# Kernel optimization log

Measured on AMD Instinct MI355X. Metric: run time of the kernel, lower is better.

## Reference

```python
"""Two-layer hybrid streaming encoder trunk, one inference step serving two request groups that share all weights.

Each layer:
  x += W_out( concat[ RG-LRU group (512), short gated conv group (256), chunked spatial-gating MLP group (256) ] )
       where all groups read slices of ONE combined input projection of RMSNorm(x)
  x += CrossAttn_4heads( RMSNorm(x), memory K/V )
  x += ConvFFN( RMSNorm(x) )   (gated MLP, causal depthwise conv width 3 on the gate branch)
Final RMSNorm.

Inputs:
  x_prompt (BATCH, SEQ, D_MODEL), x_sample (DEC_BATCH, DEC_SEQ, D_MODEL), mem_prompt (BATCH, 256, D_MODEL)
  cache_mem_k, cache_mem_v (DEPTH, DEC_BATCH, 256, 4, 256)
  state_conv_a (DEPTH, DEC_BATCH, 3, 512)     last 3 pre-conv rows of the RG-LRU branch
  state_h_a    (DEPTH, DEC_BATCH, 512)        RG-LRU hidden state
  state_conv_b (DEPTH, DEC_BATCH, 2, 256)     last 2 rows of C*(W_in x) of the short-conv mixer
  state_conv_ffn (DEPTH, DEC_BATCH, 2, D_FF)  last 2 up-projected gate rows of the ConvFFN
  followed by the weights.
Output tuple:
  (y_prompt (BATCH, SEQ, D_MODEL), y_sample (DEC_BATCH, DEC_SEQ, D_MODEL),
   new_conv_a_prompt (DEPTH, BATCH, 3, 512), new_h_a_prompt (DEPTH, BATCH, 512),
   new_conv_b_prompt (DEPTH, BATCH, 2, 256), new_conv_ffn_prompt (DEPTH, BATCH, 2, D_FF),
   new_mem_k_prompt, new_mem_v_prompt (DEPTH, BATCH, 256, 4, 256),
   new_conv_a_sample (DEPTH, DEC_BATCH, 3, 512), new_h_a_sample (DEPTH, DEC_BATCH, 512),
   new_conv_b_sample (DEPTH, DEC_BATCH, 2, 256), new_conv_ffn_sample (DEPTH, DEC_BATCH, 2, D_FF),
   new_v_chunk_sample (DEPTH, DEC_BATCH, DEC_SEQ, 256))
"""
import jax, jax.numpy as jnp
from jax import lax

D_MODEL = 1024
BATCH = 8
SEQ = 4096
DEPTH = 2
DEC_BATCH = 8
DEC_SEQ = 32

D_MIX = D_MODEL
A_WIDTH = D_MIX // 2
A_HEADS = 8
A_HD = A_WIDTH // A_HEADS
A_CONV = 4
RG_C = 8.0
B_WIDTH = D_MIX // 4
B_CONV = 3
C_WIDTH = D_MIX // 4
C_HEADS = 4
C_HD = C_WIDTH // C_HEADS
MLP_CHUNK = 128
N_MEM = 256
X_HEADS = 4
X_HD = D_MODEL // X_HEADS
D_FF = ((8 * D_MODEL // 3 + 127) // 128) * 128
FFN_CONV = 3
EPS = 1e-6
IN_COLS = 2 * A_WIDTH + 3 * B_WIDTH + 2 * C_WIDTH
SPLITS = (A_WIDTH, 2 * A_WIDTH, 2 * A_WIDTH + B_WIDTH, 2 * A_WIDTH + 2 * B_WIDTH,
          2 * A_WIDTH + 3 * B_WIDTH, 2 * A_WIDTH + 3 * B_WIDTH + C_WIDTH)


def rms_norm(x, g):
    x32 = x.astype(jnp.float32)
    y = x32 * lax.rsqrt(jnp.mean(x32 * x32, axis=-1, keepdims=True) + EPS)
    return (y * g.astype(jnp.float32)).astype(x.dtype)


def group_rms_norm(x, g):
    bsz, t, _ = x.shape
    xg = x.reshape(bsz, t, C_HEADS, C_HD).astype(jnp.float32)
    y = xg * lax.rsqrt(jnp.mean(xg * xg, axis=-1, keepdims=True) + EPS)
    return (y.reshape(bsz, t, C_WIDTH) * g.astype(jnp.float32)).astype(x.dtype)


def causal_dwconv(x, prev, w):
    width = w.shape[0]
    t = x.shape[1]
    xp = jnp.concatenate([prev.astype(x.dtype), x], axis=1)
    y = xp[:, 0:t] * w[0]
    for k in range(1, width):
        y = y + xp[:, k:k + t] * w[k]
    return y, xp[:, t:]


def rg_lru(x, h0, w_r, b_r, w_i, b_i, lam):
    bsz, t, _ = x.shape
    f32 = jnp.float32
    x32 = x.astype(f32)
    xh = x32.reshape(bsz, t, A_HEADS, A_HD)
    r = jax.nn.sigmoid(jnp.einsum('bthi,hij->bthj', xh, w_r.astype(f32)).reshape(bsz, t, A_WIDTH) + b_r.astype(f32))
    gi = jax.nn.sigmoid(jnp.einsum('bthi,hij->bthj', xh, w_i.astype(f32)).reshape(bsz, t, A_WIDTH) + b_i.astype(f32))
    log_a = -RG_C * r * jax.nn.softplus(-lam.astype(f32))
    a = jnp.exp(log_a)
    b = jnp.sqrt(-jnp.expm1(2.0 * log_a)) * (gi * x32)
    b = b.at[:, 0].add(a[:, 0] * h0.astype(f32))

    def combine(left, right):
        a_l, b_l = left
        a_r, b_rr = right
        return a_l * a_r, a_r * b_l + b_rr

    _, h = lax.associative_scan(combine, (a, b), axis=1)
    return h.astype(x.dtype), h[:, -1].astype(x.dtype)


def chunk_spatial_gate(u, v, w_s, b_s):
    bsz, t, _ = v.shape
    L = min(t, MLP_CHUNK)
    n = t // L
    mask = jnp.tril(jnp.ones((L, L), dtype=bool))
    w = jnp.where(mask, w_s[:, :L, :L], 0)
    vc = v.reshape(bsz, n, L, C_HEADS, C_HD)
    bias = jnp.transpose(b_s[:, :L])[None, None, :, :, None]
    mixed = jnp.einsum('hts,bnshc->bnthc', w, vc) + bias
    return u * mixed.reshape(bsz, t, C_WIDTH)


def memory_kv(mem, w_k, w_v):
    bsz, m, _ = mem.shape
    k = (mem @ w_k).reshape(bsz, m, X_HEADS, X_HD)
    v = (mem @ w_v).reshape(bsz, m, X_HEADS, X_HD)
    return k, v


def cross_attend(xn, k, v, w_q, w_o):
    bsz, t, _ = xn.shape
    f32 = jnp.float32
    q = (xn @ w_q).reshape(bsz, t, X_HEADS, X_HD)
    s = jnp.einsum('bthd,bmhd->bhtm', q.astype(f32), k.astype(f32)) * (X_HD ** -0.5)
    p = jax.nn.softmax(s, axis=-1)
    o = jnp.einsum('bhtm,bmhd->bthd', p, v.astype(f32)).astype(xn.dtype)
    return o.reshape(bsz, t, D_MODEL) @ w_o


def trunk_layer(x, mem_k, mem_v, conv_a_prev, h_prev, conv_b_prev, ffn_prev, lp):
    xn = rms_norm(x, lp['g_mix'])
    z = xn @ lp['w_in']
    xa, ga, xb, gb, gc, uc, vc = jnp.split(z, SPLITS, axis=-1)
    xa, conv_a_new = causal_dwconv(xa, conv_a_prev, lp['conv_a_w'])
    xa = xa + lp['conv_a_b']
    ha, h_new = rg_lru(xa, h_prev, lp['w_rg'], lp['b_rg'], lp['w_ig'], lp['b_ig'], lp['lam'])
    y_a = jax.nn.gelu(ga) * ha
    zb, conv_b_new = causal_dwconv(gc * xb, conv_b_prev, lp['conv_b_w'])
    y_b = gb * zb
    uc = jax.nn.gelu(uc)
    vc = group_rms_norm(jax.nn.gelu(vc), lp['g_v'])
    y_c = chunk_spatial_gate(uc, vc, lp['w_s'], lp['b_s'])
    x = x + jnp.concatenate([y_a, y_b, y_c], axis=-1) @ lp['w_out']
    x = x + cross_attend(rms_norm(x, lp['g_x']), mem_k, mem_v, lp['w_q'], lp['w_o'])
    gu = rms_norm(x, lp['g_ffn']) @ lp['w_up']
    g, u = jnp.split(gu, 2, axis=-1)
    g, ffn_new = causal_dwconv(g, ffn_prev, lp['conv_f_w'])
    x = x + (jax.nn.silu(g) * u) @ lp['w_down']
    return x, conv_a_new, h_new, conv_b_new, ffn_new, vc


def setup_inputs(seed: int = 0) -> dict:
    key = jax.random.key(seed)
    ks = iter(jax.random.split(key, 40))

    def nrm(shape, scale):
        return jax.random.normal(next(ks), shape, jnp.float32) * scale

    def gain(shape):
        return 1.0 + nrm(shape, 0.05)

    u = jax.random.uniform(next(ks), (DEPTH, A_WIDTH), jnp.float32, minval=0.9, maxval=0.999)
    a_base = u ** (1.0 / RG_C)
    lam = jnp.log(a_base) - jnp.log1p(-a_base)
    return {
        "x_prompt": nrm((BATCH, SEQ, D_MODEL), 1.0),
        "x_sample": nrm((DEC_BATCH, DEC_SEQ, D_MODEL), 1.0),
        "mem_prompt": nrm((BATCH, N_MEM, D_MODEL), 1.0),
        "cache_mem_k": nrm((DEPTH, DEC_BATCH, N_MEM, X_HEADS, X_HD), 1.0),
        "cache_mem_v": nrm((DEPTH, DEC_BATCH, N_MEM, X_HEADS, X_HD), 1.0),
        "state_conv_a": nrm((DEPTH, DEC_BATCH, A_CONV - 1, A_WIDTH), 1.0),
        "state_h_a": nrm((DEPTH, DEC_BATCH, A_WIDTH), 0.5),
        "state_conv_b": nrm((DEPTH, DEC_BATCH, B_CONV - 1, B_WIDTH), 1.0),
        "state_conv_ffn": nrm((DEPTH, DEC_BATCH, FFN_CONV - 1, D_FF), 1.0),
        "g_mix": gain((DEPTH, D_MODEL)),
        "w_in": nrm((DEPTH, D_MODEL, IN_COLS), D_MODEL ** -0.5),
        "conv_a_w": nrm((DEPTH, A_CONV, A_WIDTH), A_CONV ** -0.5),
        "conv_a_b": nrm((DEPTH, A_WIDTH), 0.02),
        "w_rg": nrm((DEPTH, A_HEADS, A_HD, A_HD), A_HD ** -0.5),
        "b_rg": nrm((DEPTH, A_WIDTH), 0.02),
        "w_ig": nrm((DEPTH, A_HEADS, A_HD, A_HD), A_HD ** -0.5),
        "b_ig": nrm((DEPTH, A_WIDTH), 0.02),
        "lam": lam,
        "conv_b_w": nrm((DEPTH, B_CONV, B_WIDTH), B_CONV ** -0.5),
        "g_v": gain((DEPTH, C_WIDTH)),
        "w_s": nrm((DEPTH, C_HEADS, MLP_CHUNK, MLP_CHUNK), 0.5 * MLP_CHUNK ** -0.5),
        "b_s": 1.0 + nrm((DEPTH, C_HEADS, MLP_CHUNK), 0.1),
        "w_out": nrm((DEPTH, D_MIX, D_MODEL), D_MIX ** -0.5),
        "g_x": gain((DEPTH, D_MODEL)),
        "w_q": nrm((DEPTH, D_MODEL, D_MODEL), D_MODEL ** -0.5),
        "w_k": nrm((DEPTH, D_MODEL, D_MODEL), D_MODEL ** -0.5),
        "w_v": nrm((DEPTH, D_MODEL, D_MODEL), D_MODEL ** -0.5),
        "w_o": nrm((DEPTH, D_MODEL, D_MODEL), D_MODEL ** -0.5),
        "g_ffn": gain((DEPTH, D_MODEL)),
        "w_up": nrm((DEPTH, D_MODEL, 2 * D_FF), D_MODEL ** -0.5),
        "conv_f_w": nrm((DEPTH, FFN_CONV, D_FF), FFN_CONV ** -0.5),
        "w_down": nrm((DEPTH, D_FF, D_MODEL), D_FF ** -0.5),
        "g_final": gain((D_MODEL,)),
    }


def reference(x_prompt, x_sample, mem_prompt, cache_mem_k, cache_mem_v, state_conv_a, state_h_a,
              state_conv_b, state_conv_ffn, g_mix, w_in, conv_a_w, conv_a_b, w_rg, b_rg, w_ig, b_ig,
              lam, conv_b_w, g_v, w_s, b_s, w_out, g_x, w_q, w_k, w_v, w_o, g_ffn, w_up, conv_f_w,
              w_down, g_final):
    bp = x_prompt.shape[0]
    xp, xs = x_prompt, x_sample
    p_ca, p_h, p_cb, p_cf, p_mk, p_mv = [], [], [], [], [], []
    s_ca, s_h, s_cb, s_cf, s_vc = [], [], [], [], []
    for l in range(DEPTH):
        lp = dict(g_mix=g_mix[l], w_in=w_in[l], conv_a_w=conv_a_w[l], conv_a_b=conv_a_b[l],
                  w_rg=w_rg[l], b_rg=b_rg[l], w_ig=w_ig[l], b_ig=b_ig[l], lam=lam[l],
                  conv_b_w=conv_b_w[l], g_v=g_v[l], w_s=w_s[l], b_s=b_s[l], w_out=w_out[l],
                  g_x=g_x[l], w_q=w_q[l], w_o=w_o[l], g_ffn=g_ffn[l], w_up=w_up[l],
                  conv_f_w=conv_f_w[l], w_down=w_down[l])
        mk, mv = memory_kv(mem_prompt, w_k[l], w_v[l])
        dt = xp.dtype
        xp, ca, hh, cb, cf, _ = trunk_layer(
            xp, mk, mv,
            jnp.zeros((bp, A_CONV - 1, A_WIDTH), dt), jnp.zeros((bp, A_WIDTH), dt),
            jnp.zeros((bp, B_CONV - 1, B_WIDTH), dt), jnp.zeros((bp, FFN_CONV - 1, D_FF), dt), lp)
        p_ca.append(ca); p_h.append(hh); p_cb.append(cb); p_cf.append(cf); p_mk.append(mk); p_mv.append(mv)
        xs, ca2, hh2, cb2, cf2, vc2 = trunk_layer(
            xs, cache_mem_k[l], cache_mem_v[l], state_conv_a[l], state_h_a[l],
            state_conv_b[l], state_conv_ffn[l], lp)
        s_ca.append(ca2); s_h.append(hh2); s_cb.append(cb2); s_cf.append(cf2); s_vc.append(vc2)
    y_prompt = rms_norm(xp, g_final)
    y_sample = rms_norm(xs, g_final)
    return (y_prompt, y_sample,
            jnp.stack(p_ca), jnp.stack(p_h), jnp.stack(p_cb), jnp.stack(p_cf), jnp.stack(p_mk), jnp.stack(p_mv),
            jnp.stack(s_ca), jnp.stack(s_h), jnp.stack(s_cb), jnp.stack(s_cf), jnp.stack(s_vc))
```

## Files before the change

### kernel.hip

```cpp
#include <hip/hip_runtime.h>
#include <hip/hip_cooperative_groups.h>
#include <cstdio>
#include <cstdint>
namespace cg = cooperative_groups;
#ifndef PROBE
#define PROBE 0
#endif

#define LAS __attribute__((address_space(3)))
typedef unsigned short bf16_t;
typedef short bf16x8 __attribute__((ext_vector_type(8)));
typedef float f32x4 __attribute__((ext_vector_type(4)));
typedef float f32x2 __attribute__((ext_vector_type(2)));
typedef unsigned u32x4 __attribute__((ext_vector_type(4)));
typedef unsigned u32x2 __attribute__((ext_vector_type(2)));

constexpr int D = 1024, BP = 8, SEQ = 4096, BS = 8, TS = 32, DEPTH = 2;
constexpr int MP = BP * SEQ, MS = BS * TS, MT = MP + MS;
constexpr int INC = 2304, DFF = 2816, NMEM = 256, AW = 512, BW = 256, CW = 256;
constexpr int Z_XA = 0, Z_GA = 512, Z_XB = 1024, Z_GB = 1280, Z_GC = 1536, Z_UC = 1792, Z_VC = 2048;
constexpr float EPS = 1e-6f;
constexpr int NWAVES = 8, NTHREADS = 512;

constexpr size_t O_YP = 0, O_YS = O_YP + (size_t)MP * D, O_CAP = O_YS + (size_t)MS * D, O_HAP = O_CAP + DEPTH * BP * 3 * AW,
// ... 177 lines not shown
        for (int ai = 0; ai < 2; ++ai)
#pragma unroll
            for (int m = 0; m < 4; ++m) {
                const int rl = ai * HALF + wr * 64 + m * 16 + fr;
                const f32x2 e0 = EX[rl * 4 + 0], e1 = EX[rl * 4 + 1], e2 = EX[rl * 4 + 2], e3 = EX[rl * 4 + 3];
                const float M = fmaxf(fmaxf(e0.x, e1.x), fmaxf(e2.x, e3.x));
                const float tot = e0.y * __builtin_amdgcn_exp2f((e0.x - M) * L2E) + e1.y * __builtin_amdgcn_exp2f((e1.x - M) * L2E) + e2.y * __builtin_amdgcn_exp2f((e2.x - M) * L2E) + e3.y * __builtin_amdgcn_exp2f((e3.x - M) * L2E);
                const float own = wc == 0 ? e0.x : (wc == 1 ? e1.x : (wc == 2 ? e2.x : e3.x));
                float f = __builtin_amdgcn_exp2f((own - M) * L2E) / tot;
                if (smp && (rl >> 5) != j_) f = 0.f;
                bf16_t* rowp = O + (size_t)(u.pm * BM + rl) * ldc + col0;
#pragma unroll
                for (int bj = 0; bj < 2; ++bj) { const f32x4 v0 = acc[ai][bj][m][0] * f, v1 = acc[ai][bj][m][1] * f;
                    u32x4 w; w.x = cvt_pk_bf16(v0[0], v0[1]); w.y = cvt_pk_bf16(v0[2], v0[3]); w.z = cvt_pk_bf16(v1[0], v1[1]); w.w = cvt_pk_bf16(v1[2], v1[3]);
                    *(u32x4*)(rowp + bj * HALF) = w; } }
    }
};


__device__ __forceinline__ float dpp_ror1(float v) { return __builtin_bit_cast(float, __builtin_amdgcn_update_dpp(0, __builtin_bit_cast(int, v), 0x121, 0xf, 0xf, false)); }
__device__ __forceinline__ float dpp_ror2(float v) { return __builtin_bit_cast(float, __builtin_amdgcn_update_dpp(0, __builtin_bit_cast(int, v), 0x122, 0xf, 0xf, false)); }
struct EpiAct {
    static constexpr bool PERM = true;
    bf16_t* H; bf16_t* GUs; float* sbg; float* sbu; float* sbl; const float* cfw; const float* ss;
    __device__ __forceinline__ void operator()(f32x4 (&acc)[2][2][4][2], const Unit& u, int wr, int wc, int fr, int fq, LAS unsigned char* lds) const {
        asm volatile("" : "+s"(wr), "+s"(wc));
        int lane; asm volatile("v_mbcnt_lo_u32_b32 %0, -1, 0\n\tv_mbcnt_hi_u32_b32 %0, -1, %0" : "=v"(lane));
        fr = lane & 15; fq = lane >> 4;
        const int fl = wc * 32 + 8 * fq, f0 = u.pn * 128 + fl; int rowt = wr * 64 + fr;
        {
            float rst[2][4];
            f32x4 rsl[2][4];
#pragma unroll
            for (int ai = 0; ai < 2; ++ai)
#pragma unroll
                for (int m = 0; m < 4; ++m) rsl[ai][m] = *(const f32x4*)(ss + (size_t)(u.pm * BM + ai * HALF + rowt + m * 16) * 4);
#pragma unroll
            for (int ai = 0; ai < 2; ++ai)
#pragma unroll
                for (int m = 0; m < 4; ++m) { rst[ai][m] = ss_rstd(rsl[ai][m]); }
#pragma unroll
            for (int ai = 0; ai < 2; ++ai)
#pragma unroll
                for (int m = 0; m < 4; ++m) { acc[ai][0][m][0] = acc[ai][0][m][0] * rst[ai][m]; acc[ai][0][m][1] = acc[ai][0][m][1] * rst[ai][m]; acc[ai][1][m][0] = acc[ai][1][m][0] * rst[ai][m]; acc[ai][1][m][1] = acc[ai][1][m][1] * rst[ai][m]; }
        }
        if (u.pm == 128) {
#pragma unroll
            for (int ai = 0; ai < 2; ++ai)
#pragma unroll
                for (int m = 0; m < 4; ++m) { bf16_t* rp = GUs + (size_t)(ai * HALF + rowt + m * 16) * (2 * DFF) + f0; const float sc = 1.f;
#pragma unroll
                    for (int bj = 0; bj < 2; ++bj) { const f32x4 v0 = acc[ai][bj][m][0] * sc, v1 = acc[ai][bj][m][1] * sc;
                        u32x4 w; w.x = cvt_pk_bf16(v0[0], v0[1]); w.y = cvt_pk_bf16(v0[2], v0[3]); w.z = cvt_pk_bf16(v1[0], v1[1]); w.w = cvt_pk_bf16(v1[2], v1[3]);
                        *(u32x4*)(rp + bj * DFF) = w; } }
            return;
        }
        asm volatile("" : "+v"(rowt));
        LAS float* BND = (LAS float*)(lds + LDS_EX);
        if (fr >= 14) {
#pragma unroll
            for (int ai = 0; ai < 2; ++ai)
#pragma unroll
                for (int n = 0; n < 2; ++n) *(LAS f32x4*)(BND + ((ai * 2 + wr) * 2 + (fr - 14)) * 128 + fl + 4 * n) = acc[ai][0][3][n];
            if (wr == 1) {
#pragma unroll
                for (int n = 0; n < 2; ++n) *(f32x4*)(sbl + ((size_t)u.pm * 2 + (fr - 14)) * DFF + f0 + 4 * n) = acc[1][0][3][n];
            }
        }
        asm volatile("s_waitcnt lgkmcnt(0)" ::: "memory"); __builtin_amdgcn_s_barrier(); asm volatile("" ::: "memory");
#pragma unroll
        for (int ai = 0; ai < 2; ++ai) {
            const int pg = wr == 1 ? ai * 2 : 1;
            u32x2 hp[2][4];
#pragma unroll
            for (int n = 0; n < 2; ++n) {
                const f32x4 w0 = *(const f32x4*)(cfw + f0 + 4 * n), w1 = *(const f32x4*)(cfw + DFF + f0 + 4 * n), w2 = *(const f32x4*)(cfw + 2 * DFF + f0 + 4 * n);
                const f32x4 h2 = *(const LAS f32x4*)(BND + (pg * 2 + 0) * 128 + fl + 4 * n), h1 = *(const LAS f32x4*)(BND + (pg * 2 + 1) * 128 + fl + 4 * n);
#pragma unroll
                for (int jp = 0; jp < 2; ++jp) {
                    float hv[4][2];
#pragma unroll
                    for (int jj = 0; jj < 2; ++jj) { const int j = jp * 2 + jj;
                        float r1p = h1[j], r2p = fr == 0 ? h2[j] : h1[j];
#pragma unroll
                        for (int m = 0; m < 4; ++m) { const float g = acc[ai][0][m][n][j];
                            const float r1 = dpp_ror1(g), r2 = dpp_ror2(g);
                            const float gm1 = fr >= 1 ? r1 : r1p, gm2 = fr >= 2 ? r2 : r2p;
                            r1p = r1; r2p = r2;
                            const float cv = w0[j] * gm2 + w1[j] * gm1 + w2[j] * g;
                            hv[m][jj] = silu(cv) * acc[ai][1][m][n][j]; } }
#pragma unroll
                    for (int m = 0; m < 4; ++m) { const unsigned pk = cvt_pk_bf16(hv[m][0], hv[m][1]); if (jp == 0) hp[n][m].x = pk; else hp[n][m].y = pk; }
                }
            }
#pragma unroll
            for (int m = 0; m < 4; ++m) {
                const int rl = ai * HALF + rowt + m * 16;
                if (ai == 0 && m == 0 && wr == 0 && fr < 2) {
#pragma unroll
                    for (int n = 0; n < 2; ++n) { *(f32x4*)(sbg + ((size_t)u.pm * 2 + fr) * DFF + f0 + 4 * n) = acc[0][0][0][n]; *(f32x4*)(sbu + ((size_t)u.pm * 2 + fr) * DFF + f0 + 4 * n) = acc[0][1][0][n]; }
                } else {
                    u32x4 w; w.x = hp[0][m].x; w.y = hp[0][m].y; w.z = hp[1][m].x; w.w = hp[1][m].y;
                    *(u32x4*)(H + (size_t)(u.pm * BM + rl) * DFF + f0) = w;
                }
            }
        }
    }
};

template <class Epi, class Sched, bool ALIGN_EPI>
__device__ __forceinline__ void gemm_phase(LAS unsigned char* lds, const Gemm g, const Sched& S, const Epi& E, const int wave_s) {
    const int tid = opaque_tid(wave_s), wid = __builtin_amdgcn_readfirstlane(tid >> 6), lane = tid & 63, wr = wid >> 2, wc = wid & 3, fr = lane & 15, fq = lane >> 4;
    const int nt = g.K / BK;
    unsigned voffA[2], voffB[2];
#pragma unroll
    for (int i = 0; i < 2; ++i) { int R, C; stage_rc(tid * 16 + i * 8192, R, C); const int Rb = Epi::PERM ? ((R & ~31) + perm32(R & 31)) : R;
        voffA[i] = (unsigned)(R * g.lda + C) * 2u; voffB[i] = (unsigned)(Rb * g.ldb + C) * 2u; }
    const size_t kstep = (size_t)(BK * 2);
    const size_t hstepA = (size_t)HALF * g.lda * 2, hstepB = (size_t)HALF * g.ldb * 2;
    const unsigned ldsw = (unsigned)wid * 1024u;
    const int aoff = lds_byte(wr * 64 + fr, fq * 8), boff = lds_byte(wc * 32 + fr, fq * 8);
// ... 274 lines not shown
        GRID_SYNC();
        }
        {
            LANE_STATE();
            KVSched S; S.G = G; S.c = bid >= 160 ? bid - 160 : -1; S.ws = (const char*)ws;
            pg8::Gemm g{(const bf16_t*)nullptr, (const bf16_t*)nullptr, D, D, D};
            pg8::EpiKV E{out + O_MKP + (size_t)l * BP * NMEM * D, out + O_MVP + (size_t)l * BP * NMEM * D, KBP, VTP};
            pg8::gemm_phase<pg8::EpiKV, KVSched, true>(lds, g, S, E, wave_s);
        }
#define GEMM_BF16(s_) do { const int s = (s_); pg8::GSched S; pg8::Gemm g; pg8::EpiBf16 E; E.scale = 1.f; E.ss = nullptr; E.smp = 0; \
        if (s == 0) { S.init(MT / 256, INC / 256, G, bid); S.aPm = (size_t)256 * D * 2; S.bPn = (size_t)256 * D * 2; g = pg8::Gemm{XN, WIN_T, D, D, D}; E.O = gZ; E.ldc = INC; E.ss = SSQ(3 * l); } \
        else if (s == 1) { S.init(MT / 256, D / 256, G, bid); S.aPm = (size_t)256 * D * 2; S.bPn = (size_t)256 * D * 2; g = pg8::Gemm{XN, WQ_T, D, D, D}; E.O = gQ; E.ldc = D; E.scale = 0.0625f; E.ss = SSQ(3 * l + 1); } \
        else if (s == 2) { S.init(MP / 256, 4, G, bid); S.aPm = (size_t)256 * D * 2; S.aPn = 512; S.bPn = (size_t)256 * 2048 * 2; S.bPm = 512; S.bShift = 4; g = pg8::Gemm{gP, VTP, D, 2048, 256}; E.O = gO; E.ldc = D; } \
        else { S.init(1, 32, G, (bid + G - 64) % G); S.mode = 2; g = pg8::Gemm{PS, VTS, 8192, 2048, 256}; E.O = gO + (size_t)MP * D; E.ldc = D; E.smp = 1; } \
        pg8::gemm_phase<pg8::EpiBf16, pg8::GSched, true>(lds, g, S, E, wave_s); } while (0)
#define GEMM_RES(s_) do { const int s = (s_); pg8::GSched S; S.init(MT / 256, D / 256, G, bid); pg8::Gemm g; \
        if (s == 0) { g = pg8::Gemm{gY, WOUT_T, D, D, D}; S.aPm = (size_t)256 * D * 2; } \
        else if (s == 1) { g = pg8::Gemm{gO, WO_T, D, D, D}; S.aPm = (size_t)256 * D * 2; } \
        else { g = pg8::Gemm{GU, WDN_T, DFF, DFF, DFF}; S.aPm = (size_t)256 * DFF * 2; } \
        S.bPn = (size_t)256 * g.ldb * 2; \
        pg8::EpiResid E{XN, SSQ(3 * l + 1 + s)}; \
        pg8::gemm_phase<pg8::EpiResid, pg8::GSched, true>(lds, g, S, E, wave_s); } while (0)

        for (int rep = 0; rep < 13; ++rep) { if (rep == 4 || rep == 9) continue;
          const int ndup = ((PROBE == 1 && (rep == 1 || rep == 2)) || (PROBE == 4 && rep == 1) || (PROBE == 6 && rep == 2)) ? 2 : ((PROBE == 2 && (rep == 0 || rep == 5 || rep == 6 || rep == 7 || rep == 10)) ? 2 : 1);
          for (int dup = 0; dup < ndup; ++dup) {
            if (rep == 0 || rep == 5 || rep == 7) {
                LANE_STATE();
                const int s0 = rep == 0 ? 0 : (rep == 5 ? 1 : 2), ns = rep == 7 ? 2 : 1;
                for (int q = 0; q < ns; ++q) GEMM_BF16(s0 + q);
            } else if (rep == 10) {
                LANE_STATE();
                pg8::GSched S; S.init(MT / 256, 2 * DFF / 256, G, bid); S.aPm = (size_t)256 * D * 2; S.bPn = (size_t)256 * D * 2;
                const pg8::Gemm g{XN, WUP_T, D, D, D};
                const pg8::EpiAct E{GU, GUS, SBG, SBU, SBL, INP(I_CFW) + (size_t)l * 3 * DFF, SSQ(3 * l + 2)};
                pg8::gemm_phase<pg8::EpiAct, pg8::GSched, true>(lds, g, S, E, wave_s);
            } else if (rep == 1) {
                LANE_STATE();
                {
                    LAS bf16_t* vT = (LAS bf16_t*)lds;
                    constexpr int VP = 136;
                    const float* gvp = INP(I_GV) + l * CW; const float* bsp = INP(I_BSS) + l * 4 * 128;
                    for (int un = bid; un < 8 + 256; un += G) {
                        int rowbase, nrows, sb = -1;
                        if (un < 8) { sb = un; rowbase = MP + un * TS; nrows = TS; } else { rowbase = (un - 8) * 128; nrows = 128; }
                        {
                            const int rl = tid >> 5, cgp = tid & 31;
                            f32x4 g0 = *(const f32x4*)(gvp + cgp * 8), g1 = *(const f32x4*)(gvp + cgp * 8 + 4);
                            for (int p = 0; p < nrows / 16; ++p) {
                                const int r = p * 16 + rl;
                                const u32x4 raw = *(const u32x4*)(gZ + (size_t)(rowbase + r) * INC + Z_VC + cgp * 8);
                                float v[8] = {bflo(raw.x), bfhi(raw.x), bflo(raw.y), bfhi(raw.y), bflo(raw.z), bfhi(raw.z), bflo(raw.w), bfhi(raw.w)};
                                float ss = 0.f;
#pragma unroll
                                for (int k = 0; k < 8; ++k) { v[k] = gelu_t(v[k]); ss += v[k] * v[k]; }
                                ss += shx(ss, 1, lane); ss += shx(ss, 2, lane); ss += shx(ss, 4, lane);
                                const float rstd = 1.0f / sqrtf(ss * (1.f / 64.f) + EPS);
                                const float gg[8] = {g0.x, g0.y, g0.z, g0.w, g1.x, g1.y, g1.z, g1.w};
// ... 74 lines not shown
                                ar = __builtin_amdgcn_mfma_f32_16x16x32_bf16(a0, bR[n][0], ar, 0, 0, 0); ar = __builtin_amdgcn_mfma_f32_16x16x32_bf16(a1, bR[n][1], ar, 0, 0, 0);
                                ai = __builtin_amdgcn_mfma_f32_16x16x32_bf16(a0, bI[n][0], ai, 0, 0, 0); ai = __builtin_amdgcn_mfma_f32_16x16x32_bf16(a1, bI[n][1], ai, 0, 0, 0);
#pragma unroll
                                for (int j = 0; j < 4; ++j) { pre_r[(fq * 4 + j) * 64 + n * 16 + fr] = ar[j]; pre_i[(fq * 4 + j) * 64 + n * 16 + fr] = ai[j]; }
                            }
                            LDS_WAIT();
#pragma unroll 4
                            for (int i = 0; i < 16; ++i) {
                                const float r = sigm(pre_r[i * 64 + lane] + br), gi = sigm(pre_i[i * 64 + lane] + bi);
                                const float la = -c8sp * r; float a, om;
                                if (la > -0.125f) { const float x = 2.0f * la; om = -x * (1.0f + x * (0.5f + x * (0.16666667f + x * (0.041666668f + x * (0.0083333338f + x * 0.0013888889f))))); a = 1.0f + la * (1.0f + la * (0.5f + la * (0.16666667f + la * (0.041666668f + la * 0.0083333338f)))); }
                                else { a = __expf(la); om = -expm1f(2.0f * la); }
                                const float bm = sqrtf(om);
                                h = a * h + bm * gi * xcf[i * 64 + lane]; pc = pc * a;
                                *hp = h; *pp = pc; hp += AW; pp += AW;
                            }
                            LDS_WAIT();
                        }
                        AGG[(size_t)un * 128 + lane] = pc; AGG[(size_t)un * 128 + 64 + lane] = h;
                    }
                }
                {
                    const float* cbw = INP(I_CBW) + (size_t)l * 3 * BW;
                    for (int it = gt; it < (MT / 16) * 32; it += NGT) {
                        const int rb = it >> 5, c0 = (it & 31) * 8;
                        int b, t0, T, rowbase; bool smp = rb >= MP / 16;
                        if (!smp) { b = rb >> 8; t0 = (rb & 255) * 16; T = SEQ; rowbase = rb * 16; } else { const int sbk = rb - MP / 16; b = sbk >> 1; t0 = (sbk & 1) * 16; T = TS; rowbase = MP + sbk * 16; }
                        float w0[8], w1[8], w2[8], pm2[8], pm1[8];
#pragma unroll
                        for (int k = 0; k < 8; ++k) { w0[k] = cbw[c0 + k]; w1[k] = cbw[BW + c0 + k]; w2[k] = cbw[2 * BW + c0 + k]; pm2[k] = 0.f; pm1[k] = 0.f; }
                        if (t0 == 0) { if (smp) { const float* st = INP(I_SCB) + ((size_t)(l * BS + b) * 2) * BW + c0;
#pragma unroll
                                for (int k = 0; k < 8; ++k) { pm2[k] = st[k]; pm1[k] = st[BW + k]; } } }
                        else {
#pragma unroll
                            for (int rr = 0; rr < 2; ++rr) { const bf16_t* zr = gZ + (size_t)(rowbase - 2 + rr) * INC; const u32x4 xb = *(const u32x4*)(zr + Z_XB + c0), gc = *(const u32x4*)(zr + Z_GC + c0);
                                float pv[8] = {bflo(xb.x) * bflo(gc.x), bfhi(xb.x) * bfhi(gc.x), bflo(xb.y) * bflo(gc.y), bfhi(xb.y) * bfhi(gc.y), bflo(xb.z) * bflo(gc.z), bfhi(xb.z) * bfhi(gc.z), bflo(xb.w) * bflo(gc.w), bfhi(xb.w) * bfhi(gc.w)};
#pragma unroll
                                for (int k = 0; k < 8; ++k) { if (rr == 0) pm2[k] = pv[k]; else pm1[k] = pv[k]; } }
                        }
                        for (int i = 0; i < 16; ++i) {
                            const bf16_t* zr = gZ + (size_t)(rowbase + i) * INC; const u32x4 xb = *(const u32x4*)(zr + Z_XB + c0), gc = *(const u32x4*)(zr + Z_GC + c0), gb = *(const u32x4*)(zr + Z_GB + c0);
                            const float pv[8] = {bflo(xb.x) * bflo(gc.x), bfhi(xb.x) * bfhi(gc.x), bflo(xb.y) * bflo(gc.y), bfhi(xb.y) * bfhi(gc.y), bflo(xb.z) * bflo(gc.z), bfhi(xb.z) * bfhi(gc.z), bflo(xb.w) * bflo(gc.w), bfhi(xb.w) * bfhi(gc.w)};
                            const float gbv[8] = {bflo(gb.x), bfhi(gb.x), bflo(gb.y), bfhi(gb.y), bflo(gb.z), bfhi(gb.z), bflo(gb.w), bfhi(gb.w)};
                            float yv[8];
#pragma unroll
                            for (int k = 0; k < 8; ++k) { yv[k] = gbv[k] * (w0[k] * pm2[k] + w1[k] * pm1[k] + w2[k] * pv[k]); pm2[k] = pm1[k]; pm1[k] = pv[k]; }
                            u32x4 w; w.x = pk2(yv[0], yv[1]); w.y = pk2(yv[2], yv[3]); w.z = pk2(yv[4], yv[5]); w.w = pk2(yv[6], yv[7]);
                            *(u32x4*)(gY + (size_t)(rowbase + i) * D + 512 + c0) = w;
                        }
                        if (t0 + 16 == T) { float* o = out + (smp ? O_CBS : O_CBP) + ((size_t)(l * 8 + b) * 2) * BW + c0;
#pragma unroll
                            for (int k = 0; k < 8; ++k) { o[k] = pm2[k]; o[BW + k] = pm1[k]; } }
                    }
                }
            } else if (rep == 2) {
                LANE_STATE();
                {
                    LAS float* cr = (LAS float*)lds;
                    for (int un = bid; un < 8 + 256; un += G) {
                        int b, ch, rowbase, nrows; const bool smp = un < 8;
                        if (smp) { b = un; ch = 0; rowbase = MP + b * TS; nrows = TS; } else { const int v = un - 8; b = v >> 5; ch = v & 31; rowbase = b * SEQ + ch * 128; nrows = 128; }
                        {
                            const int c = tid, hd = c >> 6, ln = c & 63; float carry = 0.f;
                            if (smp) carry = INP(I_SHA)[(size_t)(l * BS + b) * AW + c];
                            else { const float* ag = AGG + (size_t)(64 + (b << 8) + (hd << 5)) * 128 + ln; for (int k = 0; k < ch; ++k) carry = ag[(size_t)k * 128] * carry + ag[(size_t)k * 128 + 64]; }
                            cr[c] = carry;
                        }
                        __syncthreads();
                        const int c0 = (tid & 63) * 8, rsub = tid >> 6;
                        const f32x4 ca = *(const LAS f32x4*)(cr + c0), cb = *(const LAS f32x4*)(cr + c0 + 4);
                        for (int p = 0; p < nrows / 8; ++p) {
                            const int rloc = p * 8 + rsub; const size_t row = (size_t)(rowbase + rloc);
                            const f32x4 h0 = *(const f32x4*)(HLOC + row * AW + c0), h1 = *(const f32x4*)(HLOC + row * AW + c0 + 4), p0 = *(const f32x4*)(PCUM + row * AW + c0), p1 = *(const f32x4*)(PCUM + row * AW + c0 + 4);
                            const u32x4 gq = *(const u32x4*)(gZ + row * INC + Z_GA + c0);
                            const f32x4 a0 = h0 + p0 * ca, a1 = h1 + p1 * cb;
                            u32x4 w; w.x = pk2(gelu_t(bflo(gq.x)) * a0[0], gelu_t(bfhi(gq.x)) * a0[1]); w.y = pk2(gelu_t(bflo(gq.y)) * a0[2], gelu_t(bfhi(gq.y)) * a0[3]);
                            w.z = pk2(gelu_t(bflo(gq.z)) * a1[0], gelu_t(bfhi(gq.z)) * a1[1]); w.w = pk2(gelu_t(bflo(gq.w)) * a1[2], gelu_t(bfhi(gq.w)) * a1[3]);
                            *(u32x4*)(gY + row * D + c0) = w;
                            if ((smp || ch == 31) && rloc == nrows - 1) { float* o = out + (smp ? O_HAS : O_HAP) + (size_t)(l * 8 + b) * AW + c0; *(f32x4*)o = a0; *(f32x4*)(o + 4) = a1; }
                        }
                        if ((smp || ch == 31) && tid < 192) {
                            const int k = tid >> 6; const u32x4 xq = *(const u32x4*)(gZ + (size_t)(rowbase + nrows - 3 + k) * INC + Z_XA + c0);
                            float* o = out + (smp ? O_CAS : O_CAP) + ((size_t)(l * 8 + b) * 3 + k) * AW + c0;
                            *(f32x4*)o = (f32x4){bflo(xq.x), bfhi(xq.x), bflo(xq.y), bfhi(xq.y)}; *(f32x4*)(o + 4) = (f32x4){bflo(xq.z), bfhi(xq.z), bflo(xq.w), bfhi(xq.w)};
                        }
                        __syncthreads();
                    }
                }
            } else if (rep == 3 || rep == 8 || rep == 12) {
                LANE_STATE();
                GEMM_RES(rep == 3 ? 0 : (rep == 8 ? 1 : 2));
            } else if (rep == 6) {
                LANE_STATE();
                for (int sub = 0; sub < 2; ++sub) {
                    pg8::GSched S; pg8::Gemm g; pg8::EpiSoftmax E;
                    if (sub == 0) { S.init(MP / 256, 4, G, bid); S.aPm = (size_t)256 * D * 2; S.aPn = 512; S.bPn = 512; S.bPm = (size_t)256 * D * 2; S.bShift = 4; g = pg8::Gemm{gQ, KBP, D, D, 256}; E.O = gP; E.ldc = D; E.smp = 0; }
                    else { S.init(1, 32, G, (bid + G - 64) % G); S.mode = 1; g = pg8::Gemm{gQ + (size_t)MP * D, KBS, D, D, 256}; E.O = PS; E.ldc = 8192; E.smp = 1; }
                    pg8::gemm_phase<pg8::EpiSoftmax, pg8::GSched, true>(lds, g, S, E, wave_s);
                }
            } else if (rep == 11) {
                LANE_STATE();
                {
                    const float* cfw = INP(I_CFW) + (size_t)l * 3 * DFF;
                    for (int it = gt; it < (MP / 256) * (DFF / 8); it += NGT) {
                        const int pm = it / (DFF / 8), c0 = (it % (DFF / 8)) * 8, b = pm >> 4;
                        float w0[8], w1[8], w2[8], p2[8], p1[8], g0[8], g1[8], u0[8], u1[8];
#pragma unroll
                        for (int k = 0; k < 8; ++k) { w0[k] = cfw[c0 + k]; w1[k] = cfw[DFF + c0 + k]; w2[k] = cfw[2 * DFF + c0 + k]; p2[k] = 0.f; p1[k] = 0.f; }
                        if ((pm & 15) != 0) {
#pragma unroll
                            for (int k = 0; k < 8; ++k) { p2[k] = SBL[((size_t)(pm - 1) * 2 + 0) * DFF + c0 + k]; p1[k] = SBL[((size_t)(pm - 1) * 2 + 1) * DFF + c0 + k]; } }
#pragma unroll
                        for (int k = 0; k < 8; ++k) { g0[k] = SBG[((size_t)pm * 2 + 0) * DFF + c0 + k]; g1[k] = SBG[((size_t)pm * 2 + 1) * DFF + c0 + k]; u0[k] = SBU[((size_t)pm * 2 + 0) * DFF + c0 + k]; u1[k] = SBU[((size_t)pm * 2 + 1) * DFF + c0 + k]; }
                        float ha[8], hb[8];
#pragma unroll
                        for (int k = 0; k < 8; ++k) { ha[k] = silu(w0[k] * p2[k] + w1[k] * p1[k] + w2[k] * g0[k]) * u0[k]; hb[k] = silu(w0[k] * p1[k] + w1[k] * g0[k] + w2[k] * g1[k]) * u1[k]; }
                        u32x4 w; w.x = pk2(ha[0], ha[1]); w.y = pk2(ha[2], ha[3]); w.z = pk2(ha[4], ha[5]); w.w = pk2(ha[6], ha[7]);
                        *(u32x4*)(GU + (size_t)(pm * 256) * DFF + c0) = w;
                        w.x = pk2(hb[0], hb[1]); w.y = pk2(hb[2], hb[3]); w.z = pk2(hb[4], hb[5]); w.w = pk2(hb[6], hb[7]);
                        *(u32x4*)(GU + (size_t)(pm * 256 + 1) * DFF + c0) = w;
                        if ((pm & 15) == 15) { float* o = out + O_CFP + ((size_t)(l * 8 + b) * 2) * DFF + c0;
#pragma unroll
                            for (int k = 0; k < 8; ++k) { o[k] = SBL[((size_t)pm * 2 + 0) * DFF + c0 + k]; o[DFF + k] = SBL[((size_t)pm * 2 + 1) * DFF + c0 + k]; } }
                    }
                    for (int it = gt; it < (MS / 16) * (DFF / 8); it += NGT) {
                        const int sbk = it / (DFF / 8), c0 = (it % (DFF / 8)) * 8, b = sbk >> 1, t0 = (sbk & 1) * 16, rowl = sbk * 16;
                        float w0[8], w1[8], w2[8], gm2[8], gm1[8];
#pragma unroll
                        for (int k = 0; k < 8; ++k) { w0[k] = cfw[c0 + k]; w1[k] = cfw[DFF + c0 + k]; w2[k] = cfw[2 * DFF + c0 + k]; }
                        if (t0 == 0) { const float* st = INP(I_SCF) + ((size_t)(l * BS + b) * 2) * DFF + c0;
#pragma unroll
                            for (int k = 0; k < 8; ++k) { gm2[k] = st[k]; gm1[k] = st[DFF + k]; } }
                        else {
                            const u32x4 ga = *(const u32x4*)(GUS + (size_t)(rowl - 2) * (2 * DFF) + c0), gb = *(const u32x4*)(GUS + (size_t)(rowl - 1) * (2 * DFF) + c0);
                            const float a_[8] = {bflo(ga.x), bfhi(ga.x), bflo(ga.y), bfhi(ga.y), bflo(ga.z), bfhi(ga.z), bflo(ga.w), bfhi(ga.w)};
                            const float b_[8] = {bflo(gb.x), bfhi(gb.x), bflo(gb.y), bfhi(gb.y), bflo(gb.z), bfhi(gb.z), bflo(gb.w), bfhi(gb.w)};
#pragma unroll
                            for (int k = 0; k < 8; ++k) { gm2[k] = a_[k]; gm1[k] = b_[k]; }
                        }
                        for (int i = 0; i < 16; ++i) {
                            const bf16_t* gr = GUS + (size_t)(rowl + i) * (2 * DFF) + c0;
                            const u32x4 gq = *(const u32x4*)gr, uq = *(const u32x4*)(gr + DFF);
                            const float gv[8] = {bflo(gq.x), bfhi(gq.x), bflo(gq.y), bfhi(gq.y), bflo(gq.z), bfhi(gq.z), bflo(gq.w), bfhi(gq.w)};
                            const float uv[8] = {bflo(uq.x), bfhi(uq.x), bflo(uq.y), bfhi(uq.y), bflo(uq.z), bfhi(uq.z), bflo(uq.w), bfhi(uq.w)};
                            float hv[8];
#pragma unroll
                            for (int k = 0; k < 8; ++k) { const float cv = w0[k] * gm2[k] + w1[k] * gm1[k] + w2[k] * gv[k]; hv[k] = silu(cv) * uv[k]; gm2[k] = gm1[k]; gm1[k] = gv[k]; }
                            u32x4 w; w.x = pk2(hv[0], hv[1]); w.y = pk2(hv[2], hv[3]); w.z = pk2(hv[4], hv[5]); w.w = pk2(hv[6], hv[7]);
                            *(u32x4*)(GU + (size_t)(MP + rowl + i) * DFF + c0) = w;
                        }
                        if (t0 + 16 == TS) { float* o = out + O_CFS + ((size_t)(l * 8 + b) * 2) * DFF + c0;
#pragma unroll
                            for (int k = 0; k < 8; ++k) { o[k] = gm2[k]; o[DFF + k] = gm1[k]; } }
                    }
                }
            }
            GRID_SYNC();
          }
        }
    }
    {
        LANE_STATE();
        const float* gain = INP(I_GFIN);
        f32x4 gv[4];
#pragma unroll
        for (int j = 0; j < 4; ++j) gv[j] = ((const f32x4*)gain)[lane + 64 * j];
        for (int m = gw; m < MT; m += NGW) {
            f32x4* yr = (f32x4*)(out + (size_t)m * D) + lane; const u32x2* xr = (const u32x2*)(XN + (size_t)m * D) + lane;
            const float rstd = ss_rstd(*(const f32x4*)(SSQ(6) + (size_t)m * 4));
#pragma unroll
            for (int j = 0; j < 4; ++j) { const u32x2 p = xr[64 * j]; yr[64 * j] = (f32x4){bflo(p.x), bfhi(p.x), bflo(p.y), bfhi(p.y)} * rstd * gv[j]; }
        }
    }
}

extern "C" void kernel_launch(void* const* d_in, const int* in_sizes, int n_in, void* d_out, int out_size, void* d_ws, size_t ws_size, hipStream_t stream) {
    static int grid = 0;
// ... 19 lines not shown
```

Before: 2.882 ms.

## Fuse ConvFFN sample conv into up-proj epilogue and drop a grid-sync phase

The sample-group ConvFFN depthwise conv now runs inside the up-projection GEMM epilogue, seeded from the input conv state, and that epilogue writes the new conv state directly. This removes the separate GUS staging buffer. The prompt-group block-boundary fixup moves into the prologue of the down-projection phase, so the whole rep 11 phase and its grid sync disappear. Separately, the short-conv mixer loop is retiled to 8-row chunks with all loads prefetched into registers, which raises parallelism but adds register pressure and overlapping halo reads.

```diff
diff --git a/kernel.hip b/kernel.hip
--- a/kernel.hip
+++ b/kernel.hip
@@ -223,7 +223,7 @@
 __device__ __forceinline__ float dpp_ror2(float v) { return __builtin_bit_cast(float, __builtin_amdgcn_update_dpp(0, __builtin_bit_cast(int, v), 0x122, 0xf, 0xf, false)); }
 struct EpiAct {
     static constexpr bool PERM = true;
-    bf16_t* H; bf16_t* GUs; float* sbg; float* sbu; float* sbl; const float* cfw; const float* ss;
+    bf16_t* H; const float* scf; float* ocf; float* sbg; float* sbu; float* sbl; const float* cfw; const float* ss;
     __device__ __forceinline__ void operator()(f32x4 (&acc)[2][2][4][2], const Unit& u, int wr, int wc, int fr, int fq, LAS unsigned char* lds) const {
         asm volatile("" : "+s"(wr), "+s"(wc));
         int lane; asm volatile("v_mbcnt_lo_u32_b32 %0, -1, 0\n\tv_mbcnt_hi_u32_b32 %0, -1, %0" : "=v"(lane));
@@ -245,17 +245,7 @@
 #pragma unroll
                 for (int m = 0; m < 4; ++m) { acc[ai][0][m][0] = acc[ai][0][m][0] * rst[ai][m]; acc[ai][0][m][1] = acc[ai][0][m][1] * rst[ai][m]; acc[ai][1][m][0] = acc[ai][1][m][0] * rst[ai][m]; acc[ai][1][m][1] = acc[ai][1][m][1] * rst[ai][m]; }
         }
-        if (u.pm == 128) {
-#pragma unroll
-            for (int ai = 0; ai < 2; ++ai)
-#pragma unroll
-                for (int m = 0; m < 4; ++m) { bf16_t* rp = GUs + (size_t)(ai * HALF + rowt + m * 16) * (2 * DFF) + f0; const float sc = 1.f;
-#pragma unroll
-                    for (int bj = 0; bj < 2; ++bj) { const f32x4 v0 = acc[ai][bj][m][0] * sc, v1 = acc[ai][bj][m][1] * sc;
-                        u32x4 w; w.x = cvt_pk_bf16(v0[0], v0[1]); w.y = cvt_pk_bf16(v0[2], v0[3]); w.z = cvt_pk_bf16(v1[0], v1[1]); w.w = cvt_pk_bf16(v1[2], v1[3]);
-                        *(u32x4*)(rp + bj * DFF) = w; } }
-            return;
-        }
+        const bool smp = (u.pm == 128);
         asm volatile("" : "+v"(rowt));
         LAS float* BND = (LAS float*)(lds + LDS_EX);
         if (fr >= 14) {
@@ -276,7 +266,9 @@
 #pragma unroll
             for (int n = 0; n < 2; ++n) {
                 const f32x4 w0 = *(const f32x4*)(cfw + f0 + 4 * n), w1 = *(const f32x4*)(cfw + DFF + f0 + 4 * n), w2 = *(const f32x4*)(cfw + 2 * DFF + f0 + 4 * n);
-                const f32x4 h2 = *(const LAS f32x4*)(BND + (pg * 2 + 0) * 128 + fl + 4 * n), h1 = *(const LAS f32x4*)(BND + (pg * 2 + 1) * 128 + fl + 4 * n);
+                f32x4 h2 = *(const LAS f32x4*)(BND + (pg * 2 + 0) * 128 + fl + 4 * n), h1 = *(const LAS f32x4*)(BND + (pg * 2 + 1) * 128 + fl + 4 * n);
+                f32x4 t2 = h2, t1 = h1;
+                if (smp) { const float* sp = scf + (size_t)((ai * 4 + wr * 2) * 2) * DFF + f0 + 4 * n; h2 = *(const f32x4*)sp; h1 = *(const f32x4*)(sp + DFF); t2 = *(const f32x4*)(sp + 2 * DFF); t1 = *(const f32x4*)(sp + 3 * DFF); }
 #pragma unroll
                 for (int jp = 0; jp < 2; ++jp) {
                     float hv[4][2];
@@ -285,6 +277,7 @@
                         float r1p = h1[j], r2p = fr == 0 ? h2[j] : h1[j];
 #pragma unroll
                         for (int m = 0; m < 4; ++m) { const float g = acc[ai][0][m][n][j];
+                            if (m == 2 && smp) { r1p = t1[j]; r2p = fr == 0 ? t2[j] : t1[j]; }
                             const float r1 = dpp_ror1(g), r2 = dpp_ror2(g);
                             const float gm1 = fr >= 1 ? r1 : r1p, gm2 = fr >= 2 ? r2 : r2p;
                             r1p = r1; r2p = r2;
@@ -297,7 +290,11 @@
 #pragma unroll
             for (int m = 0; m < 4; ++m) {
                 const int rl = ai * HALF + rowt + m * 16;
-                if (ai == 0 && m == 0 && wr == 0 && fr < 2) {
+                if (smp && (m & 1) && fr >= 14) {
+#pragma unroll
+                    for (int n = 0; n < 2; ++n) *(f32x4*)(ocf + ((size_t)(ai * 4 + wr * 2 + (m >> 1)) * 2 + (fr - 14)) * DFF + f0 + 4 * n) = acc[ai][0][m][n];
+                }
+                if (!smp && ai == 0 && m == 0 && wr == 0 && fr < 2) {
 #pragma unroll
                     for (int n = 0; n < 2; ++n) { *(f32x4*)(sbg + ((size_t)u.pm * 2 + fr) * DFF + f0 + 4 * n) = acc[0][0][0][n]; *(f32x4*)(sbu + ((size_t)u.pm * 2 + fr) * DFF + f0 + 4 * n) = acc[0][1][0][n]; }
                 } else {
@@ -618,7 +615,7 @@
         pg8::EpiResid E{XN, SSQ(3 * l + 1 + s)}; \
         pg8::gemm_phase<pg8::EpiResid, pg8::GSched, true>(lds, g, S, E, wave_s); } while (0)
 
-        for (int rep = 0; rep < 13; ++rep) { if (rep == 4 || rep == 9) continue;
+        for (int rep = 0; rep < 13; ++rep) { if (rep == 4 || rep == 9 || rep == 11) continue;
           const int ndup = ((PROBE == 1 && (rep == 1 || rep == 2)) || (PROBE == 4 && rep == 1) || (PROBE == 6 && rep == 2)) ? 2 : ((PROBE == 2 && (rep == 0 || rep == 5 || rep == 6 || rep == 7 || rep == 10)) ? 2 : 1);
           for (int dup = 0; dup < ndup; ++dup) {
             if (rep == 0 || rep == 5 || rep == 7) {
@@ -629,7 +626,7 @@
                 LANE_STATE();
                 pg8::GSched S; S.init(MT / 256, 2 * DFF / 256, G, bid); S.aPm = (size_t)256 * D * 2; S.bPn = (size_t)256 * D * 2;
                 const pg8::Gemm g{XN, WUP_T, D, D, D};
-                const pg8::EpiAct E{GU, GUS, SBG, SBU, SBL, INP(I_CFW) + (size_t)l * 3 * DFF, SSQ(3 * l + 2)};
+                const pg8::EpiAct E{GU, INP(I_SCF) + (size_t)l * BS * 2 * DFF, out + O_CFS + (size_t)l * BS * 2 * DFF, SBG, SBU, SBL, INP(I_CFW) + (size_t)l * 3 * DFF, SSQ(3 * l + 2)};
                 pg8::gemm_phase<pg8::EpiAct, pg8::GSched, true>(lds, g, S, E, wave_s);
             } else if (rep == 1) {
                 LANE_STATE();
@@ -750,25 +747,31 @@
                 }
                 {
                     const float* cbw = INP(I_CBW) + (size_t)l * 3 * BW;
-                    for (int it = gt; it < (MT / 16) * 32; it += NGT) {
+                    for (int it = gt; it < (MT / 8) * 32; it += NGT) {
                         const int rb = it >> 5, c0 = (it & 31) * 8;
-                        int b, t0, T, rowbase; bool smp = rb >= MP / 16;
-                        if (!smp) { b = rb >> 8; t0 = (rb & 255) * 16; T = SEQ; rowbase = rb * 16; } else { const int sbk = rb - MP / 16; b = sbk >> 1; t0 = (sbk & 1) * 16; T = TS; rowbase = MP + sbk * 16; }
+                        int b, t0, T, rowbase; const bool smp = rb >= MP / 8;
+                        if (!smp) { b = rb >> 9; t0 = (rb & 511) * 8; T = SEQ; rowbase = rb * 8; } else { const int sbk = rb - MP / 8; b = sbk >> 2; t0 = (sbk & 3) * 8; T = TS; rowbase = MP + sbk * 8; }
+                        u32x4 xq[10], cq[10], bq[8];
+                        const bf16_t* zr = gZ + (size_t)rowbase * INC + c0;
+#pragma unroll
+                        for (int i = 0; i < 10; ++i) { if (i >= 2 || t0 > 0) { xq[i] = *(const u32x4*)(zr + (ptrdiff_t)(i - 2) * INC + Z_XB); cq[i] = *(const u32x4*)(zr + (ptrdiff_t)(i - 2) * INC + Z_GC); } else { xq[i] = (u32x4){0u, 0u, 0u, 0u}; cq[i] = (u32x4){0u, 0u, 0u, 0u}; } }
+#pragma unroll
+                        for (int i = 0; i < 8; ++i) bq[i] = *(const u32x4*)(zr + (size_t)i * INC + Z_GB);
                         float w0[8], w1[8], w2[8], pm2[8], pm1[8];
 #pragma unroll
-                        for (int k = 0; k < 8; ++k) { w0[k] = cbw[c0 + k]; w1[k] = cbw[BW + c0 + k]; w2[k] = cbw[2 * BW + c0 + k]; pm2[k] = 0.f; pm1[k] = 0.f; }
-                        if (t0 == 0) { if (smp) { const float* st = INP(I_SCB) + ((size_t)(l * BS + b) * 2) * BW + c0;
-#pragma unroll
-                                for (int k = 0; k < 8; ++k) { pm2[k] = st[k]; pm1[k] = st[BW + k]; } } }
-                        else {
-#pragma unroll
-                            for (int rr = 0; rr < 2; ++rr) { const bf16_t* zr = gZ + (size_t)(rowbase - 2 + rr) * INC; const u32x4 xb = *(const u32x4*)(zr + Z_XB + c0), gc = *(const u32x4*)(zr + Z_GC + c0);
-                                float pv[8] = {bflo(xb.x) * bflo(gc.x), bfhi(xb.x) * bfhi(gc.x), bflo(xb.y) * bflo(gc.y), bfhi(xb.y) * bfhi(gc.y), bflo(xb.z) * bflo(gc.z), bfhi(xb.z) * bfhi(gc.z), bflo(xb.w) * bflo(gc.w), bfhi(xb.w) * bfhi(gc.w)};
-#pragma unroll
-                                for (int k = 0; k < 8; ++k) { if (rr == 0) pm2[k] = pv[k]; else pm1[k] = pv[k]; } }
+                        for (int k = 0; k < 8; ++k) { w0[k] = cbw[c0 + k]; w1[k] = cbw[BW + c0 + k]; w2[k] = cbw[2 * BW + c0 + k]; }
+                        {
+                            const float a_[8] = {bflo(xq[0].x) * bflo(cq[0].x), bfhi(xq[0].x) * bfhi(cq[0].x), bflo(xq[0].y) * bflo(cq[0].y), bfhi(xq[0].y) * bfhi(cq[0].y), bflo(xq[0].z) * bflo(cq[0].z), bfhi(xq[0].z) * bfhi(cq[0].z), bflo(xq[0].w) * bflo(cq[0].w), bfhi(xq[0].w) * bfhi(cq[0].w)};
+                            const float b_[8] = {bflo(xq[1].x) * bflo(cq[1].x), bfhi(xq[1].x) * bfhi(cq[1].x), bflo(xq[1].y) * bflo(cq[1].y), bfhi(xq[1].y) * bfhi(cq[1].y), bflo(xq[1].z) * bflo(cq[1].z), bfhi(xq[1].z) * bfhi(cq[1].z), bflo(xq[1].w) * bflo(cq[1].w), bfhi(xq[1].w) * bfhi(cq[1].w)};
+#pragma unroll
+                            for (int k = 0; k < 8; ++k) { pm2[k] = a_[k]; pm1[k] = b_[k]; }
                         }
-                        for (int i = 0; i < 16; ++i) {
-                            const bf16_t* zr = gZ + (size_t)(rowbase + i) * INC; const u32x4 xb = *(const u32x4*)(zr + Z_XB + c0), gc = *(const u32x4*)(zr + Z_GC + c0), gb = *(const u32x4*)(zr + Z_GB + c0);
+                        if (t0 == 0 && smp) { const float* st = INP(I_SCB) + ((size_t)(l * BS + b) * 2) * BW + c0;
+#pragma unroll
+                            for (int k = 0; k < 8; ++k) { pm2[k] = st[k]; pm1[k] = st[BW + k]; } }
+#pragma unroll
+                        for (int i = 0; i < 8; ++i) {
+                            const u32x4 xb = xq[i + 2], gc = cq[i + 2], gb = bq[i];
                             const float pv[8] = {bflo(xb.x) * bflo(gc.x), bfhi(xb.x) * bfhi(gc.x), bflo(xb.y) * bflo(gc.y), bfhi(xb.y) * bfhi(gc.y), bflo(xb.z) * bflo(gc.z), bfhi(xb.z) * bfhi(gc.z), bflo(xb.w) * bflo(gc.w), bfhi(xb.w) * bfhi(gc.w)};
                             const float gbv[8] = {bflo(gb.x), bfhi(gb.x), bflo(gb.y), bfhi(gb.y), bflo(gb.z), bfhi(gb.z), bflo(gb.w), bfhi(gb.w)};
                             float yv[8];
@@ -777,7 +780,7 @@
                             u32x4 w; w.x = pk2(yv[0], yv[1]); w.y = pk2(yv[2], yv[3]); w.z = pk2(yv[4], yv[5]); w.w = pk2(yv[6], yv[7]);
                             *(u32x4*)(gY + (size_t)(rowbase + i) * D + 512 + c0) = w;
                         }
-                        if (t0 + 16 == T) { float* o = out + (smp ? O_CBS : O_CBP) + ((size_t)(l * 8 + b) * 2) * BW + c0;
+                        if (t0 + 8 == T) { float* o = out + (smp ? O_CBS : O_CBP) + ((size_t)(l * 8 + b) * 2) * BW + c0;
 #pragma unroll
                             for (int k = 0; k < 8; ++k) { o[k] = pm2[k]; o[BW + k] = pm1[k]; } }
                     }
@@ -818,6 +821,33 @@
                 }
             } else if (rep == 3 || rep == 8 || rep == 12) {
                 LANE_STATE();
+                if (rep == 12) {
+                    const float* cfw = INP(I_CFW) + (size_t)l * 3 * DFF;
+                    pg8::GSched S0; S0.init(MT / 256, D / 256, G, bid); pg8::Unit u0;
+                    for (int i = 0; S0.next(i, u0); ++i) {
+                        const int pm = u0.pm; if (pm >= 128 || tid >= DFF / 8) continue;
+                        const int c0 = tid * 8, b = pm >> 4;
+                        float w0[8], w1[8], w2[8], p2[8], p1[8], g0[8], g1[8], u0_[8], u1_[8];
+#pragma unroll
+                        for (int k = 0; k < 8; ++k) { w0[k] = cfw[c0 + k]; w1[k] = cfw[DFF + c0 + k]; w2[k] = cfw[2 * DFF + c0 + k]; p2[k] = 0.f; p1[k] = 0.f; }
+                        if ((pm & 15) != 0) {
+#pragma unroll
+                            for (int k = 0; k < 8; ++k) { p2[k] = SBL[((size_t)(pm - 1) * 2 + 0) * DFF + c0 + k]; p1[k] = SBL[((size_t)(pm - 1) * 2 + 1) * DFF + c0 + k]; } }
+#pragma unroll
+                        for (int k = 0; k < 8; ++k) { g0[k] = SBG[((size_t)pm * 2 + 0) * DFF + c0 + k]; g1[k] = SBG[((size_t)pm * 2 + 1) * DFF + c0 + k]; u0_[k] = SBU[((size_t)pm * 2 + 0) * DFF + c0 + k]; u1_[k] = SBU[((size_t)pm * 2 + 1) * DFF + c0 + k]; }
+                        float ha[8], hb[8];
+#pragma unroll
+                        for (int k = 0; k < 8; ++k) { ha[k] = silu(w0[k] * p2[k] + w1[k] * p1[k] + w2[k] * g0[k]) * u0_[k]; hb[k] = silu(w0[k] * p1[k] + w1[k] * g0[k] + w2[k] * g1[k]) * u1_[k]; }
+                        u32x4 w; w.x = pk2(ha[0], ha[1]); w.y = pk2(ha[2], ha[3]); w.z = pk2(ha[4], ha[5]); w.w = pk2(ha[6], ha[7]);
+                        *(u32x4*)(GU + (size_t)(pm * 256) * DFF + c0) = w;
+                        w.x = pk2(hb[0], hb[1]); w.y = pk2(hb[2], hb[3]); w.z = pk2(hb[4], hb[5]); w.w = pk2(hb[6], hb[7]);
+                        *(u32x4*)(GU + (size_t)(pm * 256 + 1) * DFF + c0) = w;
+                        if ((pm & 15) == 15 && u0.pn == 0) { float* o = out + O_CFP + ((size_t)(l * 8 + b) * 2) * DFF + c0;
+#pragma unroll
+                            for (int k = 0; k < 8; ++k) { o[k] = SBL[((size_t)pm * 2 + 0) * DFF + c0 + k]; o[DFF + k] = SBL[((size_t)pm * 2 + 1) * DFF + c0 + k]; } }
+                    }
+                    asm volatile("s_waitcnt vmcnt(0)" ::: "memory"); __syncthreads();
+                }
                 GEMM_RES(rep == 3 ? 0 : (rep == 8 ? 1 : 2));
             } else if (rep == 6) {
                 LANE_STATE();
@@ -826,62 +856,6 @@
                     if (sub == 0) { S.init(MP / 256, 4, G, bid); S.aPm = (size_t)256 * D * 2; S.aPn = 512; S.bPn = 512; S.bPm = (size_t)256 * D * 2; S.bShift = 4; g = pg8::Gemm{gQ, KBP, D, D, 256}; E.O = gP; E.ldc = D; E.smp = 0; }
                     else { S.init(1, 32, G, (bid + G - 64) % G); S.mode = 1; g = pg8::Gemm{gQ + (size_t)MP * D, KBS, D, D, 256}; E.O = PS; E.ldc = 8192; E.smp = 1; }
                     pg8::gemm_phase<pg8::EpiSoftmax, pg8::GSched, true>(lds, g, S, E, wave_s);
-                }
-            } else if (rep == 11) {
-                LANE_STATE();
-                {
-                    const float* cfw = INP(I_CFW) + (size_t)l * 3 * DFF;
-                    for (int it = gt; it < (MP / 256) * (DFF / 8); it += NGT) {
-                        const int pm = it / (DFF / 8), c0 = (it % (DFF / 8)) * 8, b = pm >> 4;
-                        float w0[8], w1[8], w2[8], p2[8], p1[8], g0[8], g1[8], u0[8], u1[8];
-#pragma unroll
-                        for (int k = 0; k < 8; ++k) { w0[k] = cfw[c0 + k]; w1[k] = cfw[DFF + c0 + k]; w2[k] = cfw[2 * DFF + c0 + k]; p2[k] = 0.f; p1[k] = 0.f; }
-                        if ((pm & 15) != 0) {
-#pragma unroll
-                            for (int k = 0; k < 8; ++k) { p2[k] = SBL[((size_t)(pm - 1) * 2 + 0) * DFF + c0 + k]; p1[k] = SBL[((size_t)(pm - 1) * 2 + 1) * DFF + c0 + k]; } }
-#pragma unroll
-                        for (int k = 0; k < 8; ++k) { g0[k] = SBG[((size_t)pm * 2 + 0) * DFF + c0 + k]; g1[k] = SBG[((size_t)pm * 2 + 1) * DFF + c0 + k]; u0[k] = SBU[((size_t)pm * 2 + 0) * DFF + c0 + k]; u1[k] = SBU[((size_t)pm * 2 + 1) * DFF + c0 + k]; }
-                        float ha[8], hb[8];
-#pragma unroll
-                        for (int k = 0; k < 8; ++k) { ha[k] = silu(w0[k] * p2[k] + w1[k] * p1[k] + w2[k] * g0[k]) * u0[k]; hb[k] = silu(w0[k] * p1[k] + w1[k] * g0[k] + w2[k] * g1[k]) * u1[k]; }
-                        u32x4 w; w.x = pk2(ha[0], ha[1]); w.y = pk2(ha[2], ha[3]); w.z = pk2(ha[4], ha[5]); w.w = pk2(ha[6], ha[7]);
-                        *(u32x4*)(GU + (size_t)(pm * 256) * DFF + c0) = w;
-                        w.x = pk2(hb[0], hb[1]); w.y = pk2(hb[2], hb[3]); w.z = pk2(hb[4], hb[5]); w.w = pk2(hb[6], hb[7]);
-                        *(u32x4*)(GU + (size_t)(pm * 256 + 1) * DFF + c0) = w;
-                        if ((pm & 15) == 15) { float* o = out + O_CFP + ((size_t)(l * 8 + b) * 2) * DFF + c0;
-#pragma unroll
-                            for (int k = 0; k < 8; ++k) { o[k] = SBL[((size_t)pm * 2 + 0) * DFF + c0 + k]; o[DFF + k] = SBL[((size_t)pm * 2 + 1) * DFF + c0 + k]; } }
-                    }
-                    for (int it = gt; it < (MS / 16) * (DFF / 8); it += NGT) {
-                        const int sbk = it / (DFF / 8), c0 = (it % (DFF / 8)) * 8, b = sbk >> 1, t0 = (sbk & 1) * 16, rowl = sbk * 16;
-                        float w0[8], w1[8], w2[8], gm2[8], gm1[8];
-#pragma unroll
-                        for (int k = 0; k < 8; ++k) { w0[k] = cfw[c0 + k]; w1[k] = cfw[DFF + c0 + k]; w2[k] = cfw[2 * DFF + c0 + k]; }
-                        if (t0 == 0) { const float* st = INP(I_SCF) + ((size_t)(l * BS + b) * 2) * DFF + c0;
-#pragma unroll
-                            for (int k = 0; k < 8; ++k) { gm2[k] = st[k]; gm1[k] = st[DFF + k]; } }
-                        else {
-                            const u32x4 ga = *(const u32x4*)(GUS + (size_t)(rowl - 2) * (2 * DFF) + c0), gb = *(const u32x4*)(GUS + (size_t)(rowl - 1) * (2 * DFF) + c0);
-                            const float a_[8] = {bflo(ga.x), bfhi(ga.x), bflo(ga.y), bfhi(ga.y), bflo(ga.z), bfhi(ga.z), bflo(ga.w), bfhi(ga.w)};
-                            const float b_[8] = {bflo(gb.x), bfhi(gb.x), bflo(gb.y), bfhi(gb.y), bflo(gb.z), bfhi(gb.z), bflo(gb.w), bfhi(gb.w)};
-#pragma unroll
-                            for (int k = 0; k < 8; ++k) { gm2[k] = a_[k]; gm1[k] = b_[k]; }
-                        }
-                        for (int i = 0; i < 16; ++i) {
-                            const bf16_t* gr = GUS + (size_t)(rowl + i) * (2 * DFF) + c0;
-                            const u32x4 gq = *(const u32x4*)gr, uq = *(const u32x4*)(gr + DFF);
-                            const float gv[8] = {bflo(gq.x), bfhi(gq.x), bflo(gq.y), bfhi(gq.y), bflo(gq.z), bfhi(gq.z), bflo(gq.w), bfhi(gq.w)};
-                            const float uv[8] = {bflo(uq.x), bfhi(uq.x), bflo(uq.y), bfhi(uq.y), bflo(uq.z), bfhi(uq.z), bflo(uq.w), bfhi(uq.w)};
-                            float hv[8];
-#pragma unroll
-                            for (int k = 0; k < 8; ++k) { const float cv = w0[k] * gm2[k] + w1[k] * gm1[k] + w2[k] * gv[k]; hv[k] = silu(cv) * uv[k]; gm2[k] = gm1[k]; gm1[k] = gv[k]; }
-                            u32x4 w; w.x = pk2(hv[0], hv[1]); w.y = pk2(hv[2], hv[3]); w.z = pk2(hv[4], hv[5]); w.w = pk2(hv[6], hv[7]);
-                            *(u32x4*)(GU + (size_t)(MP + rowl + i) * DFF + c0) = w;
-                        }
-                        if (t0 + 16 == TS) { float* o = out + O_CFS + ((size_t)(l * 8 + b) * 2) * DFF + c0;
-#pragma unroll
-                            for (int k = 0; k < 8; ++k) { o[k] = gm2[k]; o[DFF + k] = gm1[k]; } }
-                    }
                 }
             }
             GRID_SYNC();
```

After: 2.855 ms. About the same (-0.9%).
